# Kernel optimization log

Hardware: AMD Instinct MI355X
Metric: run time of the kernel (lower is better)

Reference implementation:

```python
import jax
import jax.numpy as jnp
from jax import lax
import numpy as np

D_MODEL = 1024
BATCH = 16
SEQ = 256
DEPTH = 4
DEC_BATCH = 4
DEC_SEQ = 2048
PAST_LEN = 256

GRID_W = 64
N_MIXERS = 3
N_POOL = len(range(0, DEPTH, N_MIXERS))
N_MLA = len(range(1, DEPTH, N_MIXERS))
N_NA = len(range(2, DEPTH, N_MIXERS))

POOL_WINDOWS = (2, 4, 8, 16)
POOL_GROUPS = len(POOL_WINDOWS)
POOL_GROUP_DIM = D_MODEL // POOL_GROUPS

MLA_HEADS = 8
QK_NOPE = 128
QK_ROPE = 64
V_HEAD = 128
Q_LORA = D_MODEL // 2
KV_LORA = D_MODEL // 4
MLA_WIDTH = MLA_HEADS * V_HEAD
MLA_SCALE = (QK_NOPE + QK_ROPE) ** -0.5

NA_HEADS = 16
NA_HEAD_DIM = 64
NA_WIDTH = NA_HEADS * NA_HEAD_DIM
NA_WIN_R = 8
NA_WIN_C = 16
NA_Q_COLS = 16
NA_K_COLS = 2 * NA_WIN_C
NA_SCALE = NA_HEAD_DIM ** -0.5

Q_BLOCK = 128
ROPE_BASE = 10000.0
LN_EPS = 1e-5
RMS_EPS = 1e-6
NEG_INF = -1e30
DEEPNORM_ALPHA = (2 * DEPTH) ** 0.25
DEEPNORM_BETA = (8 * DEPTH) ** -0.25


def layer_norm(x, g, b):
    xf = x.astype(jnp.float32)
    mu = jnp.mean(xf, -1, keepdims=True)
    var = jnp.mean(jnp.square(xf - mu), -1, keepdims=True)
    return ((xf - mu) * lax.rsqrt(var + LN_EPS) * g + b).astype(x.dtype)


def rms_norm(x, g):
    xf = x.astype(jnp.float32)
    return (xf * lax.rsqrt(jnp.mean(xf * xf, -1, keepdims=True) + RMS_EPS) * g).astype(x.dtype)


def adaln(cond, w, b):
    m = jax.nn.silu(cond) @ w + b
    return jnp.split(m[:, None, :], 3, axis=-1)


def axial_rope(x):
    L, dr = x.shape[1], x.shape[-1]
    nf = dr // 4
    inv = ROPE_BASE ** (-jnp.arange(nf, dtype=jnp.float32) / nf)
    t = jnp.arange(L)
    pos = jnp.stack([t // GRID_W, t % GRID_W], -1).astype(jnp.float32)
    ang = pos[:, :, None] * inv
    shape = (1, L) + (1,) * (x.ndim - 3) + (2, nf)
    cos = jnp.cos(ang).reshape(shape)
    sin = jnp.sin(ang).reshape(shape)
    xs = x.astype(jnp.float32).reshape(x.shape[:-1] + (2, 2 * nf))
    x1, x2 = jnp.split(xs, 2, axis=-1)
    out = jnp.concatenate([x1 * cos - x2 * sin, x1 * sin + x2 * cos], -1)
    return out.reshape(x.shape).astype(x.dtype)


def blocked_attention(q, k, v, scale):
    B, Lq, H, dk = q.shape
    nb = Lq // Q_BLOCK
    qb = q.reshape(B, nb, Q_BLOCK, H, dk).transpose(1, 0, 2, 3, 4)

    def one_block(qblk):
        s = jnp.einsum('bqhd,bkhd->bhqk', qblk, k).astype(jnp.float32) * scale
        p = jax.nn.softmax(s, axis=-1)
        return jnp.einsum('bhqk,bkhd->bqhd', p.astype(v.dtype), v)

    o = lax.map(one_block, qb)
    return o.transpose(1, 0, 2, 3, 4).reshape(B, Lq, H, v.shape[-1])


def pool_branch(h, w_in, w_grp, scale, w_out):
    u, z = jnp.split(h @ w_in, 2, axis=-1)
    B, L, _ = u.shape
    ug = u.reshape(B, L, POOL_GROUPS, POOL_GROUP_DIM).astype(jnp.float32)
    csum = jnp.concatenate([jnp.zeros_like(ug[:, :1]), jnp.cumsum(ug, axis=1)], axis=1)
    t = jnp.arange(L)[:, None]
    w = jnp.array(POOL_WINDOWS)[None, :]
    lo = jnp.clip(t - w // 2, 0, L)
    hi = jnp.clip(t + w - w // 2, 0, L)
    gi = jnp.arange(POOL_GROUPS)[None, :]
    win_sum = csum[:, hi, gi] - csum[:, lo, gi]
    cnt = (hi - lo).astype(jnp.float32)[None, :, :, None]
    mixed = (win_sum / cnt - ug).astype(h.dtype)
    mixed = jnp.einsum('blgc,gcd->blgd', mixed, w_grp).reshape(B, L, D_MODEL) * scale
    return (mixed * jax.nn.silu(z)) @ w_out


def mla_inputs(h, w_in, q_norm, w_uq, kv_norm):
    B, L, _ = h.shape
    cq, ckv, kr, z = jnp.split(h @ w_in, [Q_LORA, Q_LORA + KV_LORA, Q_LORA + KV_LORA + QK_ROPE], axis=-1)
    q = (rms_norm(cq, q_norm) @ w_uq).reshape(B, L, MLA_HEADS, QK_NOPE + QK_ROPE)
    return q, rms_norm(ckv, kv_norm), kr, z


def mla_keys_values(ckv, kr, w_ukv):
    B, L, _ = ckv.shape
    kv = (ckv @ w_ukv).reshape(B, L, MLA_HEADS, QK_NOPE + V_HEAD)
    k_nope, v = jnp.split(kv, [QK_NOPE], axis=-1)
    k = jnp.concatenate([k_nope, jnp.broadcast_to(kr[:, :, None, :], (B, L, MLA_HEADS, QK_ROPE))], axis=-1)
    return k, v


def mla_context(h, w_in, q_norm, w_uq, kv_norm, w_ukv, w_out):
    B, L, _ = h.shape
    q, ckv, kr, z = mla_inputs(h, w_in, q_norm, w_uq, kv_norm)
    k, v = mla_keys_values(ckv, kr, w_ukv)
    o = blocked_attention(q, k, v, MLA_SCALE)
    y = (o.reshape(B, L, MLA_WIDTH) * jax.nn.silu(z)) @ w_out
    return y, ckv, kr


def mla_latent(h, ckv_ctx, kr_ctx, w_in, q_norm, w_uq, kv_norm, w_ukv, w_out):
    B, L, _ = h.shape
    q, ckv, kr, z = mla_inputs(h, w_in, q_norm, w_uq, kv_norm)
    q = jnp.concatenate([q[..., :QK_NOPE], axial_rope(q[..., QK_NOPE:])], axis=-1)
    k_ctx, v_ctx = mla_keys_values(ckv_ctx, kr_ctx, w_ukv)
    k_lat, v_lat = mla_keys_values(ckv, axial_rope(kr), w_ukv)
    k = jnp.concatenate([k_ctx, k_lat], axis=1)
    v = jnp.concatenate([v_ctx, v_lat], axis=1)
    o = blocked_attention(q, k, v, MLA_SCALE)
    return (o.reshape(B, L, MLA_WIDTH) * jax.nn.silu(z)) @ w_out


def na_inputs(h, w_in):
    B, L, _ = h.shape
    q, k, v, z = jnp.split(h @ w_in, 4, axis=-1)
    shp = (B, L, NA_HEADS, NA_HEAD_DIM)
    return q.reshape(shp), k.reshape(shp), v.reshape(shp), z


def na_context(h, w_in, w_out):
    B, L, _ = h.shape
    q, k, v, z = na_inputs(h, w_in)
    o = blocked_attention(q, k, v, NA_SCALE)
    y = (o.reshape(B, L, NA_WIDTH) * jax.nn.silu(z)) @ w_out
    return y, k, v


def neighbourhood_attention(q, k, v, k_ctx, v_ctx, rpb):
    B, L, H, dh = q.shape
    rows = L // GRID_W
    kr = min(NA_WIN_R, rows)
    ncb = GRID_W // NA_Q_COLS
    qcols = np.arange(GRID_W).reshape(ncb, NA_Q_COLS)
    cstart = np.clip(qcols - NA_WIN_C // 2, 0, GRID_W - NA_WIN_C)
    bstart = np.clip(np.arange(ncb) * NA_Q_COLS - NA_WIN_C // 2, 0, GRID_W - NA_K_COLS)
    kcols = bstart[:, None] + np.arange(NA_K_COLS)
    col_valid = (kcols[:, None, :] >= cstart[:, :, None]) & (kcols[:, None, :] < cstart[:, :, None] + NA_WIN_C)
    dc_idx = np.clip(kcols[:, None, :] - qcols[:, :, None] + NA_WIN_C - 1, 0, 2 * NA_WIN_C - 2)
    qg = q.reshape(B, rows, GRID_W, H, dh).transpose(1, 0, 2, 3, 4)
    kg = k.reshape(B, rows, GRID_W, H, dh)
    vg = v.reshape(B, rows, GRID_W, H, dh)
    n_loc = kr * NA_K_COLS

    def row_block(args):
        r, q_r = args
        rs = jnp.clip(r - kr // 2, 0, rows - kr)
        kb = lax.dynamic_slice_in_dim(kg, rs, kr, axis=1)[:, :, kcols]
        vb = lax.dynamic_slice_in_dim(vg, rs, kr, axis=1)[:, :, kcols]
        qb = q_r.reshape(B, ncb, NA_Q_COLS, H, dh)
        s_loc = jnp.einsum('bjqhd,bajkhd->bhjqak', qb, kb).astype(jnp.float32) * NA_SCALE
        dr_idx = rs + jnp.arange(kr) - r + NA_WIN_R - 1
        bias = rpb[:, dr_idx[:, None, None, None], dc_idx[None]]
        s_loc = s_loc + bias.transpose(0, 2, 3, 1, 4)[None].astype(jnp.float32)
        s_loc = jnp.where(col_valid[None, None, :, :, None, :], s_loc, NEG_INF)
        s_loc = s_loc.reshape(B, H, ncb, NA_Q_COLS, n_loc)
        s_ctx = jnp.einsum('bjqhd,bchd->bhjqc', qb, k_ctx).astype(jnp.float32) * NA_SCALE
        p = jax.nn.softmax(jnp.concatenate([s_loc, s_ctx], axis=-1), axis=-1).astype(v.dtype)
        p_loc = p[..., :n_loc].reshape(B, H, ncb, NA_Q_COLS, kr, NA_K_COLS)
        o = jnp.einsum('bhjqak,bajkhd->bjqhd', p_loc, vb) + jnp.einsum('bhjqc,bchd->bjqhd', p[..., n_loc:], v_ctx)
        return o.reshape(B, GRID_W, H, dh)

    o = lax.map(row_block, (jnp.arange(rows), qg))
    return o.transpose(1, 0, 2, 3, 4).reshape(B, L, H * dh)


def na_latent(h, k_ctx, v_ctx, w_in, rpb, w_out):
    q, k, v, z = na_inputs(h, w_in)
    o = neighbourhood_attention(q, k, v, k_ctx, v_ctx, rpb)
    return (o * jax.nn.silu(z)) @ w_out


def setup_inputs(seed: int = 0) -> dict:
    key = jax.random.key(seed)
    ks = jax.random.split(key, 25)
    f32 = jnp.float32
    nrm = lambda k, shape, s=1.0: jax.random.normal(k, shape, f32) * s
    D = D_MODEL
    return {
        'x_prompt': nrm(ks[0], (BATCH, SEQ, D)),
        'x_sample': nrm(ks[1], (DEC_BATCH, DEC_SEQ, D)),
        'cache_mla_ckv': nrm(ks[2], (DEC_BATCH, N_MLA, PAST_LEN, KV_LORA)),
        'cache_mla_krope': nrm(ks[3], (DEC_BATCH, N_MLA, PAST_LEN, QK_ROPE)),
        'cache_na_k': nrm(ks[4], (DEC_BATCH, N_NA, PAST_LEN, NA_HEADS, NA_HEAD_DIM)),
        'cache_na_v': nrm(ks[5], (DEC_BATCH, N_NA, PAST_LEN, NA_HEADS, NA_HEAD_DIM)),
        'c': nrm(ks[6], (DEC_BATCH, D)),
        'c_ctx': nrm(ks[7], (D,)),
        'ada_w': nrm(ks[8], (DEPTH, D, 3 * D), 0.5 * D ** -0.5),
        'ada_b': nrm(ks[9], (DEPTH, 3 * D), 0.02),
        'ln_g': 1.0 + nrm(ks[10], (DEPTH, D), 0.02),
        'ln_b': nrm(ks[11], (DEPTH, D), 0.02),
        'pool_w_in': nrm(ks[12], (N_POOL, D, 2 * D), D ** -0.5),
        'pool_w_grp': nrm(ks[13], (N_POOL, POOL_GROUPS, POOL_GROUP_DIM, POOL_GROUP_DIM), POOL_GROUP_DIM ** -0.5),
        'pool_scale': 1.0 + nrm(ks[14], (N_POOL, D), 0.02),
        'pool_w_out': nrm(ks[15], (N_POOL, D, D), DEEPNORM_BETA * D ** -0.5),
        'mla_w_in': nrm(ks[16], (N_MLA, D, Q_LORA + KV_LORA + QK_ROPE + MLA_WIDTH), D ** -0.5),
        'mla_q_norm': 1.0 + nrm(ks[17], (N_MLA, Q_LORA), 0.02),
        'mla_w_uq': nrm(ks[18], (N_MLA, Q_LORA, MLA_HEADS * (QK_NOPE + QK_ROPE)), Q_LORA ** -0.5),
        'mla_kv_norm': 1.0 + nrm(ks[19], (N_MLA, KV_LORA), 0.02),
        'mla_w_ukv': nrm(ks[20], (N_MLA, KV_LORA, MLA_HEADS * (QK_NOPE + V_HEAD)), KV_LORA ** -0.5),
        'mla_w_out': nrm(ks[21], (N_MLA, MLA_WIDTH, D), DEEPNORM_BETA * MLA_WIDTH ** -0.5),
        'na_w_in': nrm(ks[22], (N_NA, D, 4 * NA_WIDTH), D ** -0.5),
        'na_rpb': nrm(ks[23], (N_NA, NA_HEADS, 2 * NA_WIN_R - 1, 2 * NA_WIN_C - 1), 0.1),
        'na_w_out': nrm(ks[24], (N_NA, NA_WIDTH, D), DEEPNORM_BETA * NA_WIDTH ** -0.5),
    }


def reference(x_prompt, x_sample, cache_mla_ckv, cache_mla_krope, cache_na_k, cache_na_v, c, c_ctx,
              ada_w, ada_b, ln_g, ln_b, pool_w_in, pool_w_grp, pool_scale, pool_w_out,
              mla_w_in, mla_q_norm, mla_w_uq, mla_kv_norm, mla_w_ukv, mla_w_out,
              na_w_in, na_rpb, na_w_out):
    yp = x_prompt
    ys = x_sample
# ... rest of the reference not shown
```

## Files before the change

kernel.hip:

```cpp
#include <hip/hip_runtime.h>
#include <hip/hip_cooperative_groups.h>
#include <stdint.h>
#include <string.h>
#include <stdio.h>
namespace cg = cooperative_groups;

#ifndef MULTI_LAUNCH
#define MULTI_LAUNCH 0
#endif

typedef __attribute__((ext_vector_type(8))) short bf16x8;
typedef __attribute__((ext_vector_type(4))) float f32x4;
typedef __attribute__((ext_vector_type(16))) float f32x16;
typedef __attribute__((ext_vector_type(4))) uint32_t u32x4;
typedef unsigned short u16;
#define DI __device__ __forceinline__
#define MFMA32(a, b, c) __builtin_amdgcn_mfma_f32_32x32x16_bf16((a), (b), (c), 0, 0, 0)
#define MFMA16(a, b, c) __builtin_amdgcn_mfma_f32_16x16x32_bf16((a), (b), (c), 0, 0, 0)

constexpr int TC = 4096, TL = 8192, T = 12288;
constexpr int KVR = 4096 + 4 * 2304;
constexpr float LOG2E = 1.4426950408889634f;
constexpr float ALPHA = 1.681792830507429f;
constexpr float MLA_QS = 0.07216878364870323f * LOG2E;
constexpr float NA_QS = 0.125f * LOG2E;
constexpr int SMEM_BYTES = 81920;
constexpr int NPHASE = 22;

constexpr size_t OUT_YS = 4194304, OUT_CKV = 12582912, OUT_KR = 13631488, OUT_NAK = 13893632, OUT_NAV = 18087936;

struct MatDesc { const float* src; u16* dst; int K, Nsrc, Ndst, tile0; };

struct Params {
  const float *x_prompt, *x_sample, *cache_ckv, *cache_kr, *cache_nak, *cache_nav, *c, *c_ctx, *ada_w, *ada_b, *ln_g, *ln_b;
  const float *pool_scale, *mla_q_norm, *mla_kv_norm, *na_rpb;
  float* out;
  float* mod;
  u16 *H, *SZ, *GO;
  u16 *Wpin, *Wgrp, *Wpout, *Wmin, *Wuq, *Wukv, *Wmout, *Wnin, *Wnout;
  u16 *U, *MIX, *PM;
  float* RAW; u16 *AO, *CQN, *CKVN, *KR, *Q, *KN, *VT;
  u16 *NQ, *NK, *NVT, *NAO;
  unsigned* bar;
  MatDesc mats[18];
  int nmat_tiles; int pad0;
};

DI float bf2f(u16 v) { return __uint_as_float(((uint32_t)v) << 16); }
typedef __attribute__((ext_vector_type(2))) float f32x2;
typedef __attribute__((ext_vector_type(2))) __bf16 bf16x2_t;
DI uint32_t pk2(float a, float b) { f32x2 v = {a, b}; return __builtin_bit_cast(uint32_t, __builtin_convertvector(v, bf16x2_t)); }
DI u16 f2bf(float x) { return (u16)(pk2(x, x) & 0xffffu); }
DI float silu(float v) { return v / (1.f + __expf(-v)); }
DI int cond_of(int t) { return t < TC ? 0 : 1 + ((t - TC) >> 11); }
DI int kvrow_of(int t) { return t < TC ? t : TC + ((t - TC) >> 11) * 2304 + 256 + ((t - TC) & 2047); }
DI int perm16(int key) { const int k = key & 15; return (key & ~15) | (k & 3) | ((k >> 1) & 4) | ((k << 1) & 8); }
DI float wave_sum(float v) {
#pragma unroll
  for (int o = 32; o >= 1; o >>= 1) v += __shfl_xor(v, o);
  return v;
}

#define XB_TMO      128
#define XB_XCNT(j)  (256  + 64 * (j))
#define XB_XSUB(j)  (1280 + 64 * (j))
#define XB_XGEN(j)  (2304 + 64 * (j))
#define XB_TOP      3328
#define XB_TOPGEN   3392
#define XCD_BAR_WORDS 3456
#define XB_SPIN_CAP (1u << 22)
#define LAS __attribute__((address_space(3)))
DI unsigned xb_ld(unsigned* p) { return __hip_atomic_load(p, __ATOMIC_RELAXED, __HIP_MEMORY_SCOPE_AGENT); }
DI unsigned xb_add(unsigned* p, unsigned v) { return __hip_atomic_fetch_add(p, v, __ATOMIC_RELAXED, __HIP_MEMORY_SCOPE_AGENT); }
DI unsigned xb_xcc_id() { return (unsigned)__builtin_amdgcn_s_getreg((3 << 11) | 20) & 0xFu; }
#define XB_SPIN(cond, bar) do { unsigned _sp = 0; while (cond) { __builtin_amdgcn_s_sleep(1); \
    if ((++_sp & 255u) == 0u) { if (xb_ld(&(bar)[XB_TMO])) break; if (_sp > XB_SPIN_CAP) { atomicAdd(&(bar)[XB_TMO], 1u); break; } } } } while (0)
struct XcdBarrier { unsigned* bar; unsigned x; unsigned nloc, nx; };
DI XcdBarrier xcd_barrier_post(unsigned* bar) {
  XcdBarrier b; b.bar = bar; b.x = xb_xcc_id(); b.nloc = 0u; b.nx = 0u;
  if (threadIdx.x == 0) (void)xb_add(&bar[XB_XCNT(b.x)], 1u);
  return b;
}
DI void xcd_barrier_complete(unsigned* bar, unsigned x, unsigned& nloc, unsigned& nx) {
  const unsigned G = gridDim.x * gridDim.y * gridDim.z;
  unsigned sum, cnt, mine, sp = 0u;
  for (;;) {
    sum = 0u; cnt = 0u; mine = 0u;
#pragma unroll
    for (unsigned j = 0; j < 16; ++j) { const unsigned c = xb_ld(&bar[XB_XCNT(j)]); sum += c; cnt += (c > 0u) ? 1u : 0u; mine = (j == x) ? c : mine; }
    if (sum == G) break;
    __builtin_amdgcn_s_sleep(1);
    if ((++sp & 255u) == 0u) { if (xb_ld(&bar[XB_TMO])) break; if (sp > XB_SPIN_CAP) { atomicAdd(&bar[XB_TMO], 1u); break; } }
  }
  nloc = mine > 0u ? mine : 1u; nx = cnt > 0u ? cnt : 1u;
}
DI void xcd_barrier(XcdBarrier& b) {
  asm volatile("s_waitcnt vmcnt(0)" ::: "memory");
  __syncthreads();
  unsigned nloc = b.nloc, nx = b.nx;
  if (threadIdx.x == 0) {
    unsigned* bar = b.bar;
    __builtin_amdgcn_s_waitcnt(0);
    if (nloc == 0u) { xcd_barrier_complete(bar, b.x, nloc, nx); }
    const unsigned old = xb_add(&bar[XB_XSUB(b.x)], 1u);
    const unsigned gen = old / nloc;
    if (old + 1u == (gen + 1u) * nloc) {
      __builtin_amdgcn_fence(__ATOMIC_RELEASE, "agent");
      asm volatile("s_waitcnt vmcnt(0)" ::: "memory");
      const unsigned og = xb_add(&bar[XB_TOP], 1u);
      const unsigned tg = og / nx;
      if (og + 1u == (tg + 1u) * nx) xb_add(&bar[XB_TOPGEN], 1u);
      else XB_SPIN(xb_ld(&bar[XB_TOPGEN]) == tg, bar);
      __builtin_amdgcn_fence(__ATOMIC_ACQUIRE, "agent");
      xb_add(&bar[XB_XGEN(b.x)], 1u);
      asm volatile("s_waitcnt vmcnt(0)" ::: "memory");
    } else {
      XB_SPIN(xb_ld(&bar[XB_XGEN(b.x)]) == gen, bar);
      __builtin_amdgcn_fence(__ATOMIC_ACQUIRE, "agent");
      asm volatile("s_waitcnt vmcnt(0)" ::: "memory");
    }
  }
// ... 717 lines not shown
      __builtin_amdgcn_global_load_lds((const void*)(ksrc + (size_t)(key0 + 32) * 1024), (LAS void*)(wb + 4096), 16, 0, 0);
      __builtin_amdgcn_global_load_lds((const void*)(vsrc + key0), (LAS void*)(wb + 8192), 16, 0, 0);
      __builtin_amdgcn_global_load_lds((const void*)(vsrc + (size_t)32 * 2304 + key0), (LAS void*)(wb + 8192 + 4096), 16, 0, 0);
    }
    const char* Kc = smem + (tl & 3) * 16384;
    const char* Vc = Kc + 8192;
    const bool local = tl >= 4;
    const int gr = rs0 + tl - 4;
    const int nh = local ? 1 : 2;
    for (int hh = 0; hh < nh; hh++) {
      const int koff = local ? bstart : hh * 32;
      f32x16 s0;
#pragma unroll
      for (int r = 0; r < 16; r++) s0[r] = 0.f;
      const int krow = koff + kap;
      const char* kp = Kc + krow * 128;
      const int swK = (krow >> 1) & 7;
#pragma unroll
      for (int s = 0; s < 4; s++) s0 = MFMA32(*(const bf16x8*)(kp + (((2 * s + lh) ^ swK) << 4)), qf[s], s0);
      if (local) {
        const bool rowvalid = (gr >= rsq) && (gr < rsq + 8);
        const int dr = rowvalid ? min(max(gr - qr + 7, 0), 14) : 15;
        const float* bp = bl + dr * 64 + ab;
#pragma unroll
        for (int i = 0; i < 16; i++) s0[i] += bp[16 * (i >> 3) + (i & 7)] + am[i];
      }
      float mx = s0[0];
#pragma unroll
      for (int r = 1; r < 16; r++) mx = fmaxf(mx, s0[r]);
      mx = fmaxf(mx, __shfl_xor(mx, 32));
      if (__any(mx > m + 8.f)) {
        const float mn = fmaxf(m, mx);
        const float alpha = __builtin_amdgcn_exp2f(m - mn);
        m = mn;
        l *= alpha;
#pragma unroll
        for (int d = 0; d < 2; d++)
#pragma unroll
          for (int r = 0; r < 16; r++) o[d][r] *= alpha;
      }
      float ps = 0.f;
#pragma unroll
      for (int r = 0; r < 16; r++) { s0[r] = __builtin_amdgcn_exp2f(s0[r] - m); ps += s0[r]; }
      l += ps;
      const char* vp = Vc + l31 * 128;
      const int vch = (koff >> 3) + lh;
#pragma unroll
      for (int sp = 0; sp < 2; sp++) {
        u32x4 pw;
        pw[0] = pk2(s0[8 * sp + 0], s0[8 * sp + 1]); pw[1] = pk2(s0[8 * sp + 2], s0[8 * sp + 3]);
        pw[2] = pk2(s0[8 * sp + 4], s0[8 * sp + 5]); pw[3] = pk2(s0[8 * sp + 6], s0[8 * sp + 7]);
        const bf16x8 pf = __builtin_bit_cast(bf16x8, pw);
        const int vo = ((vch + 2 * sp) ^ swV) << 4;
#pragma unroll
        for (int d = 0; d < 2; d++) o[d] = MFMA32(*(const bf16x8*)(vp + d * 32 * 128 + vo), pf, o[d]);
      }
    }
    if (tl + 3 < ntile) asm volatile("s_waitcnt vmcnt(8)" ::: "memory");
    else if (tl + 2 < ntile) asm volatile("s_waitcnt vmcnt(4)" ::: "memory");
    else asm volatile("s_waitcnt vmcnt(0)" ::: "memory");
    asm volatile("s_waitcnt lgkmcnt(0)" ::: "memory");
    __builtin_amdgcn_s_barrier();
  }
  l += __shfl_xor(l, 32);
  const float inv = 1.f / l;
  const u16* szrow = p.SZ + (size_t)t * 1024 + h * 64;
  u16* orow = p.NAO + (size_t)t * 1024 + h * 64;
#pragma unroll
  for (int d = 0; d < 2; d++)
#pragma unroll
    for (int g = 0; g < 4; g++) {
      const int d0 = d * 32 + 8 * g + 4 * lh;
      const uint2 z = *(const uint2*)(szrow + d0);
      uint2 v;
      v.x = pk2(o[d][4 * g] * inv * bf2f((u16)(z.x & 0xffff)), o[d][4 * g + 1] * inv * bf2f((u16)(z.x >> 16)));
      v.y = pk2(o[d][4 * g + 2] * inv * bf2f((u16)(z.y & 0xffff)), o[d][4 * g + 3] * inv * bf2f((u16)(z.y >> 16)));
      *(uint2*)(orow + d0) = v;
    }
}

DI void ph_prep(const Params& p, char* smem) {
  const int tid = threadIdx.x;
  const int ntr = p.nmat_tiles;
  const int ntot = ntr + 192;
  for (int tile = blockIdx.x; tile < ntot; tile += gridDim.x) {
    __syncthreads();
    if (tile >= 192) {
      const int ttile = tile - 192;
      int mi = 0;
      for (int i = 1; i < 18; i++) if (ttile >= p.mats[i].tile0) mi = i;
      const float* src = p.mats[mi].src; u16* dst = p.mats[mi].dst;
      const int K = p.mats[mi].K, Nsrc = p.mats[mi].Nsrc, Ndst = p.mats[mi].Ndst;
      const int lt = ttile - p.mats[mi].tile0;
      const int ntn = Ndst >> 6;
      const int kt = lt / ntn, nt = lt - kt * ntn;
      float* ts = (float*)smem;
#pragma unroll
      for (int i = 0; i < 4; i++) {
        const int k = i * 16 + (tid >> 4), n4 = (tid & 15) * 4, n = nt * 64 + n4;
        float4 v = {0.f, 0.f, 0.f, 0.f};
        if (n < Nsrc) v = *(const float4*)(src + (size_t)(kt * 64 + k) * Nsrc + n);
        ts[k * 65 + n4] = v.x; ts[k * 65 + n4 + 1] = v.y; ts[k * 65 + n4 + 2] = v.z; ts[k * 65 + n4 + 3] = v.w;
      }
      __syncthreads();
      const int n = tid >> 2, kc = (tid & 3) * 16;
      uint32_t w[8];
#pragma unroll
      for (int e = 0; e < 8; e++) w[e] = pk2(ts[(kc + 2 * e) * 65 + n], ts[(kc + 2 * e + 1) * 65 + n]);
      u16* dp = dst + (size_t)(nt * 64 + n) * K + kt * 64 + kc;
      uint4 v0; v0.x = w[0]; v0.y = w[1]; v0.z = w[2]; v0.w = w[3];
      uint4 v1; v1.x = w[4]; v1.y = w[5]; v1.z = w[6]; v1.w = w[7];
      *(uint4*)dp = v0; *(uint4*)(dp + 8) = v1;
    } else {
      const int at = tile;
      const int layer = at / 48, c0 = (at - layer * 48) * 64;
      float* sc = (float*)smem;
      float* red = sc + 5 * 1024;
      for (int i = tid; i < 5 * 1024; i += 256) {
        const int n = i >> 10, k = i & 1023;
        const float v = (n == 0) ? p.c_ctx[k] : p.c[(n - 1) * 1024 + k];
        sc[i] = silu(v);
      }
      __syncthreads();
      const int c4 = (tid & 15) * 4, kg = tid >> 4;
      float acc[5][4];
#pragma unroll
      for (int n = 0; n < 5; n++) { acc[n][0] = 0.f; acc[n][1] = 0.f; acc[n][2] = 0.f; acc[n][3] = 0.f; }
      const float* w = p.ada_w + (size_t)layer * 1024 * 3072 + c0 + c4;
#pragma unroll 4
      for (int kk = 0; kk < 64; kk++) {
        const int k = kg * 64 + kk;
        const float4 wv = *(const float4*)(w + (size_t)k * 3072);
#pragma unroll
        for (int n = 0; n < 5; n++) {
          const float s = sc[n * 1024 + k];
          acc[n][0] += s * wv.x; acc[n][1] += s * wv.y; acc[n][2] += s * wv.z; acc[n][3] += s * wv.w;
        }
      }
#pragma unroll
      for (int n = 0; n < 5; n++) {
        float4 r; r.x = acc[n][0]; r.y = acc[n][1]; r.z = acc[n][2]; r.w = acc[n][3];
        *(float4*)(red + (kg * 5 + n) * 64 + c4) = r;
      }
      __syncthreads();
      for (int o = tid; o < 320; o += 256) {
        const int n = o >> 6, cc = o & 63;
        float s = 0.f;
#pragma unroll
        for (int g = 0; g < 16; g++) s += red[(g * 5 + n) * 64 + cc];
        s += p.ada_b[layer * 3072 + c0 + cc];
        p.mod[(layer * 5 + n) * 3072 + c0 + cc] = s;
      }
    }
  }
}

DI void ph_h0(const Params& p) {
  for (int idx = blockIdx.x * 256 + threadIdx.x; idx < T * 128; idx += gridDim.x * 256) {
    const int t = idx >> 7, c0 = (idx & 127) * 8;
    const float* xr = (t < TC) ? p.x_prompt + (size_t)t * 1024 : p.x_sample + (size_t)(t - TC) * 1024;
    const float* md = p.mod + cond_of(t) * 3072;
    const float4 x0 = *(const float4*)(xr + c0), x1 = *(const float4*)(xr + c0 + 4);
    const float4 sh0 = *(const float4*)(md + c0), sh1 = *(const float4*)(md + c0 + 4);
    const float4 sc0 = *(const float4*)(md + 1024 + c0), sc1 = *(const float4*)(md + 1024 + c0 + 4);
    uint4 v;
    v.x = pk2(x0.x * (1.f + sc0.x) + sh0.x, x0.y * (1.f + sc0.y) + sh0.y);
    v.y = pk2(x0.z * (1.f + sc0.z) + sh0.z, x0.w * (1.f + sc0.w) + sh0.w);
    v.z = pk2(x1.x * (1.f + sc1.x) + sh1.x, x1.y * (1.f + sc1.y) + sh1.y);
    v.w = pk2(x1.z * (1.f + sc1.z) + sh1.z, x1.w * (1.f + sc1.w) + sh1.w);
    *(uint4*)(p.H + (size_t)t * 1024 + c0) = v;
  }
}

template <class Epi>
DI void gemm_phase(const u16* A, int lda, const u16* Bt, int ldb, int K, int MT, int NT, char* smem, const Epi& epi) {
  const int ntile = MT * NT;
  for (int tile = blockIdx.x; tile < ntile; tile += gridDim.x) {
    const int nt = tile / MT, mt = tile - nt * MT;
    gemm_tile<3>(A, lda, Bt, ldb, K, mt * 192, nt * 128, 0, smem, epi);
  }
}

template <class Epi>
DI void gemm_phase_st(const u16* A, int lda, const u16* Bt, int ldb, int K, int MT, int NT, char* smem, const Epi& epi) {
  const int ntile = MT * NT;
  for (int tile = blockIdx.x; tile < ntile; tile += gridDim.x) {
    const int nt = tile / MT, mt = tile - nt * MT;
    gemm_tile<3, Epi, true>(A, lda, Bt, ldb, K, mt * 192, nt * 128, 0, smem, epi);
  }
}

DI void unpack8(const u32x4& u, float* f) {
  f[0] = __uint_as_float(u[0] << 16); f[1] = __uint_as_float(u[0] & 0xffff0000u);
  f[2] = __uint_as_float(u[1] << 16); f[3] = __uint_as_float(u[1] & 0xffff0000u);
  f[4] = __uint_as_float(u[2] << 16); f[5] = __uint_as_float(u[2] & 0xffff0000u);
  f[6] = __uint_as_float(u[3] << 16); f[7] = __uint_as_float(u[3] & 0xffff0000u);
}
template <int HW>
DI void mix_item(const Params& p, int rpair) {
  const int lane = threadIdx.x & 63;
  constexpr int g = (HW == 1) ? 0 : (HW == 2) ? 1 : (HW == 4) ? 2 : 3;
  constexpr int NR = 8 + 2 * HW;
  const int c0 = (g * 32 + (lane & 31)) * 8;
  const int t0 = (rpair * 2 + (lane >> 5)) * 8;
  int s0, L, tt0;
  if (t0 < TC) { s0 = t0 & ~255; tt0 = t0 & 255; L = 256; } else { s0 = TC + ((t0 - TC) & ~2047); tt0 = (t0 - TC) & 2047; L = 2048; }
  u32x4 rows[NR];
#pragma unroll
  for (int r = 0; r < NR; r++) {
    const int tt = tt0 - HW + r;
    u32x4 v = {0u, 0u, 0u, 0u};
    if (tt >= 0 && tt < L) v = *(const u32x4*)(p.U + (size_t)(s0 + tt) * 1024 + c0);
    rows[r] = v;
  }
  float sum[8];
#pragma unroll
  for (int k = 0; k < 8; k++) sum[k] = 0.f;
#pragma unroll
  for (int r = 0; r < 2 * HW; r++) {
    float f[8]; unpack8(rows[r], f);
#pragma unroll
    for (int k = 0; k < 8; k++) sum[k] += f[k];
  }
#pragma unroll
  for (int e = 0; e < 8; e++) {
    const int tt = tt0 + e;
    const int lo = max(tt - HW, 0), hi = min(tt + HW, L);
    const float ic = 1.f / (float)(hi - lo);
    float own[8]; unpack8(rows[e + HW], own);
    u32x4 v;
    v[0] = pk2(sum[0] * ic - own[0], sum[1] * ic - own[1]);
    v[1] = pk2(sum[2] * ic - own[2], sum[3] * ic - own[3]);
    v[2] = pk2(sum[4] * ic - own[4], sum[5] * ic - own[5]);
    v[3] = pk2(sum[6] * ic - own[6], sum[7] * ic - own[7]);
    *(u32x4*)(p.MIX + (size_t)(s0 + tt) * 1024 + c0) = v;
    if (e < 7) {
      float fo[8], fi[8]; unpack8(rows[e], fo); unpack8(rows[e + 2 * HW], fi);
#pragma unroll
      for (int k = 0; k < 8; k++) sum[k] += fi[k] - fo[k];
    }
  }
}
DI void ph_mix(const Params& p) {
  const int wid = threadIdx.x >> 6;
  for (int item = blockIdx.x * 4 + wid; item < 768 * 4; item += gridDim.x * 4) {
    const int rpair = item >> 2, g = item & 3;
    if (g == 0) mix_item<1>(p, rpair);
    else if (g == 1) mix_item<2>(p, rpair);
    else if (g == 2) mix_item<4>(p, rpair);
    else mix_item<8>(p, rpair);
  }
}

DI void ph_pool_g2(const Params& p, int j, char* smem) {
  EpiPoolG2 epi{p.PM, p.SZ, p.pool_scale + j * 1024};
  for (int tile = blockIdx.x; tile < 64 * 8; tile += gridDim.x) {
    const int gn = tile / 64, mt = tile - gn * 64;
    const int g = gn >> 1, ns = gn & 1;
    gemm_tile<3>(p.MIX + g * 256, 1024, p.Wgrp + (size_t)(j * 4 + g) * 65536, 256, 256, mt * 192, ns * 128, g * 256, smem, epi);
  }
}

DI void ph_ln(const Params& p, int layer) {
  const int lane = threadIdx.x & 63, wid = threadIdx.x >> 6;
  const float* g = p.ln_g + layer * 1024;
  const float* bb = p.ln_b + layer * 1024;
  const int nw = gridDim.x * 4;
  for (int row0 = blockIdx.x * 4 + wid; row0 < T; row0 += 2 * nw) {
    const int row1 = row0 + nw;
    const bool has1 = row1 < T;
    const int r1 = has1 ? row1 : row0;
    float* xr0 = p.out + (size_t)row0 * 1024;
    float* xr1 = p.out + (size_t)r1 * 1024;
    const float* xi0 = (layer > 0) ? xr0 : ((row0 < TC) ? p.x_prompt + (size_t)row0 * 1024 : p.x_sample + (size_t)(row0 - TC) * 1024);
    const float* xi1 = (layer > 0) ? xr1 : ((r1 < TC) ? p.x_prompt + (size_t)r1 * 1024 : p.x_sample + (size_t)(r1 - TC) * 1024);
    float4 v0[4], v1[4];
#pragma unroll
    for (int i = 0; i < 4; i++) {
      v0[i] = *(const float4*)(xi0 + i * 256 + lane * 4); v1[i] = *(const float4*)(xi1 + i * 256 + lane * 4);
      const uint2 g0 = *(const uint2*)(p.GO + (size_t)row0 * 1024 + i * 256 + lane * 4);
      const uint2 g1 = *(const uint2*)(p.GO + (size_t)r1 * 1024 + i * 256 + lane * 4);
      v0[i].x = ALPHA * v0[i].x + bf2f((u16)(g0.x & 0xffff)); v0[i].y = ALPHA * v0[i].y + bf2f((u16)(g0.x >> 16));
      v0[i].z = ALPHA * v0[i].z + bf2f((u16)(g0.y & 0xffff)); v0[i].w = ALPHA * v0[i].w + bf2f((u16)(g0.y >> 16));
      v1[i].x = ALPHA * v1[i].x + bf2f((u16)(g1.x & 0xffff)); v1[i].y = ALPHA * v1[i].y + bf2f((u16)(g1.x >> 16));
      v1[i].z = ALPHA * v1[i].z + bf2f((u16)(g1.y & 0xffff)); v1[i].w = ALPHA * v1[i].w + bf2f((u16)(g1.y >> 16));
    }
    float s0 = 0.f, s1 = 0.f;
#pragma unroll
    for (int i = 0; i < 4; i++) { s0 += v0[i].x + v0[i].y + v0[i].z + v0[i].w; s1 += v1[i].x + v1[i].y + v1[i].z + v1[i].w; }
    const float mu0 = wave_sum(s0) * (1.f / 1024.f), mu1 = wave_sum(s1) * (1.f / 1024.f);
    float q0 = 0.f, q1 = 0.f;
#pragma unroll
    for (int i = 0; i < 4; i++) {
      v0[i].x -= mu0; v0[i].y -= mu0; v0[i].z -= mu0; v0[i].w -= mu0;
      v1[i].x -= mu1; v1[i].y -= mu1; v1[i].z -= mu1; v1[i].w -= mu1;
      q0 += v0[i].x * v0[i].x + v0[i].y * v0[i].y + v0[i].z * v0[i].z + v0[i].w * v0[i].w;
      q1 += v1[i].x * v1[i].x + v1[i].y * v1[i].y + v1[i].z * v1[i].z + v1[i].w * v1[i].w;
    }
    const float rs0 = rsqrtf(wave_sum(q0) * (1.f / 1024.f) + 1e-5f);
    const float rs1 = rsqrtf(wave_sum(q1) * (1.f / 1024.f) + 1e-5f);
    const float* md0 = p.mod + ((layer + 1) * 5 + cond_of(row0)) * 3072;
    const float* md1 = p.mod + ((layer + 1) * 5 + cond_of(has1 ? row1 : row0)) * 3072;
#pragma unroll
    for (int i = 0; i < 4; i++) {
      const int cc = i * 256 + lane * 4;
      const float4 gg = *(const float4*)(g + cc), be = *(const float4*)(bb + cc);
      float4 y0, y1;
      y0.x = v0[i].x * rs0 * gg.x + be.x; y0.y = v0[i].y * rs0 * gg.y + be.y; y0.z = v0[i].z * rs0 * gg.z + be.z; y0.w = v0[i].w * rs0 * gg.w + be.w;
      y1.x = v1[i].x * rs1 * gg.x + be.x; y1.y = v1[i].y * rs1 * gg.y + be.y; y1.z = v1[i].z * rs1 * gg.z + be.z; y1.w = v1[i].w * rs1 * gg.w + be.w;
      *(float4*)(xr0 + cc) = y0;
      if (has1) *(float4*)(xr1 + cc) = y1;
      if (layer < 3) {
        const float4 sh0 = *(const float4*)(md0 + cc), sc0 = *(const float4*)(md0 + 1024 + cc);
        const float4 sh1 = *(const float4*)(md1 + cc), sc1 = *(const float4*)(md1 + 1024 + cc);
        uint2 h0, h1;
        h0.x = pk2(y0.x * (1.f + sc0.x) + sh0.x, y0.y * (1.f + sc0.y) + sh0.y);
        h0.y = pk2(y0.z * (1.f + sc0.z) + sh0.z, y0.w * (1.f + sc0.w) + sh0.w);
        h1.x = pk2(y1.x * (1.f + sc1.x) + sh1.x, y1.y * (1.f + sc1.y) + sh1.y);
        h1.y = pk2(y1.z * (1.f + sc1.z) + sh1.z, y1.w * (1.f + sc1.w) + sh1.w);
        *(uint2*)(p.H + (size_t)row0 * 1024 + cc) = h0;
        if (has1) *(uint2*)(p.H + (size_t)row1 * 1024 + cc) = h1;
      }
    }
  }
}

DI void ph_mla_norm(const Params& p) {
  const int lane = threadIdx.x & 63, wid = threadIdx.x >> 6;
  for (int row = blockIdx.x * 4 + wid; row < T + 1024; row += gridDim.x * 4) {
    if (row < T) {
      const float* rr = p.RAW + (size_t)row * 768;
      const float4 a0 = *(const float4*)(rr + lane * 8), a1 = *(const float4*)(rr + lane * 8 + 4);
      const float4 k0 = *(const float4*)(rr + 512 + lane * 4);
// ... 39 lines not shown
  for (int kt = k0; kt < kend; kt += kstep) {
    const int nt = kt / 104, mt = kt - nt * 104;
    gemm_tile<2, EpiMlaKV, true>(p.CKVN, 256, p.Wukv, 256, 256, mt * 128, nt * 128, 0, smem, ekv);
  }
}

DI void ph_mla_attn(const Params& p, char* smem) {
  const int wid = threadIdx.x >> 6, l31 = threadIdx.x & 31;
  for (int u = blockIdx.x; u < 768; u += gridDim.x) {
    int t0, kvrow0, nkeys, Lk, h; size_t vbase;
    if (u < 512) {
      const int xcd = u & 7, slot = u >> 3; const int pair = xcd * 4 + (slot >> 4); const int qb = slot & 15;
      const int b = pair >> 3; h = pair & 7;
      t0 = TC + b * 2048 + qb * 128 + wid * 32; kvrow0 = TC + b * 2304; nkeys = 2304; Lk = 2304;
      vbase = (size_t)16 * 8 * 128 * 256 + (size_t)b * (8 * 128 * 2304) + (size_t)h * 128 * 2304;
    } else {
      const int v = u - 512; const int b = v >> 4; h = (v >> 1) & 7; const int qb = v & 1;
      t0 = b * 256 + qb * 128 + wid * 32; kvrow0 = b * 256; nkeys = 256; Lk = 256;
      vbase = (size_t)b * (8 * 128 * 256) + (size_t)h * 128 * 256;
    }
    const int t = t0 + l31;
    attn_dense_block<8, 4, 4>(smem, p.Q + (size_t)t * 1536 + h * 192, p.KN + (size_t)kvrow0 * 1024 + h * 128, 1024,
                             p.KR + (size_t)kvrow0 * 64, p.VT + vbase, Lk, nkeys,
                             p.SZ + (size_t)t * 1024 + h * 128, p.AO + (size_t)t * 1024 + h * 128);
  }
}

DI void ph_na_g1(const Params& p, char* smem) {
  EpiNaG1 epi{p.NQ, p.NK, p.NVT, p.SZ, p.out + OUT_NAK, p.out + OUT_NAV};
  const int n1 = 64 * 32;
  for (int tile = blockIdx.x; tile < n1 + 64; tile += gridDim.x) {
    if (tile < n1) {
      const int nt = tile / 64, mt = tile - nt * 64;
      gemm_tile<3, EpiNaG1, true>(p.H, 1024, p.Wnin, 1024, 1024, mt * 192, nt * 128, 0, smem, epi);
    } else {
      const int ct = tile - n1;
      const int b = ct >> 4, p0 = (ct & 15) * 16;
      const int c4 = threadIdx.x * 4;
      const size_t kvb = (size_t)TC + b * 2304;
      u16* vtb = p.NVT + (size_t)16 * 1024 * 256 + (size_t)b * (1024 * 2304);
      float vv[4][16];
#pragma unroll
      for (int i = 0; i < 16; i++) {
        const size_t src = ((size_t)(b * 256 + p0 + i)) * 1024 + c4;
        const float4 k = *(const float4*)(p.cache_nak + src);
        uint2 kv; kv.x = pk2(k.x, k.y); kv.y = pk2(k.z, k.w);
        *(uint2*)(p.NK + (kvb + p0 + i) * 1024 + c4) = kv;
        const float4 v = *(const float4*)(p.cache_nav + src);
        vv[0][i] = v.x; vv[1][i] = v.y; vv[2][i] = v.z; vv[3][i] = v.w;
      }
#pragma unroll
      for (int e = 0; e < 4; e++) {
        uint4 w0, w1;
        w0.x = pk2(vv[e][0], vv[e][1]); w0.y = pk2(vv[e][2], vv[e][3]); w0.z = pk2(vv[e][4], vv[e][5]); w0.w = pk2(vv[e][6], vv[e][7]);
        w1.x = pk2(vv[e][8], vv[e][9]); w1.y = pk2(vv[e][10], vv[e][11]); w1.z = pk2(vv[e][12], vv[e][13]); w1.w = pk2(vv[e][14], vv[e][15]);
        u16* dp = vtb + (size_t)(c4 + e) * 2304 + p0;
        *(uint4*)dp = w0; *(uint4*)(dp + 8) = w1;
      }
    }
  }
}

DI void ph_na_attn(const Params& p, char* smem) {
  const int wid = threadIdx.x >> 6, l31 = threadIdx.x & 31;
  for (int u = blockIdx.x; u < 1024 + 512; u += gridDim.x) {
    if (u < 1024) {
      const int xcd = u & 7, slot = u >> 3;
      const int pair = xcd * 8 + (slot >> 4), rpair = slot & 15;
      attn_na_block(p, smem, pair >> 4, pair & 15, rpair);
    } else {
      const int v = u - 1024;
      const int b = v >> 5, h = (v >> 1) & 15, qb = v & 1;
      const int t = b * 256 + qb * 128 + wid * 32 + l31;
      attn_dense_block<4, 0, 2>(smem, p.NQ + (size_t)t * 1024 + h * 64, p.NK + (size_t)(b * 256) * 1024 + h * 64, 1024, nullptr,
                               p.NVT + (size_t)b * (1024 * 256) + (size_t)h * 64 * 256, 256, 256,
                               p.SZ + (size_t)t * 1024 + h * 64, p.NAO + (size_t)t * 1024 + h * 64);
    }
  }
}

template <int ph>
DI void run_phase(const Params& p, char* smem) {
  if constexpr (ph == 0) ph_prep(p, smem);
  else if constexpr (ph == 1) ph_h0(p);
  else if constexpr (ph == 2 || ph == 17) {
    constexpr int j = (ph == 2) ? 0 : 1;
    EpiPoolG1 e{p.U, p.SZ};
    gemm_phase(p.H, 1024, p.Wpin + (size_t)j * 2048 * 1024, 1024, 1024, 64, 16, smem, e);
  }
  else if constexpr (ph == 3 || ph == 18) ph_mix(p);
  else if constexpr (ph == 4 || ph == 19) ph_pool_g2(p, (ph == 4) ? 0 : 1, smem);
  else if constexpr (ph == 5) {
    EpiG3 e{p.GO, p.mod};
    gemm_phase_st(p.PM, 1024, p.Wpout, 1024, 1024, 64, 8, smem, e);
  }
  else if constexpr (ph == 20) {
    EpiG3 e{p.GO, p.mod + 3 * 5 * 3072};
    gemm_phase_st(p.PM, 1024, p.Wpout + (size_t)1024 * 1024, 1024, 1024, 64, 8, smem, e);
  }
  else if constexpr (ph == 6) ph_ln(p, 0);
  else if constexpr (ph == 21) ph_ln(p, 3);
  else if constexpr (ph == 7) {
    EpiMlaG1 e{p.RAW, p.KR, p.SZ, p.out + OUT_KR};
    gemm_phase(p.H, 1024, p.Wmin, 1024, 1024, 64, 15, smem, e);
  }
  else if constexpr (ph == 8) ph_mla_norm(p);
  else if constexpr (ph == 9) ph_mla_g2(p, smem);
  else if constexpr (ph == 10) ph_mla_attn(p, smem);
  else if constexpr (ph == 11) {
    EpiG3 e{p.GO, p.mod + 1 * 5 * 3072};
    gemm_phase_st(p.AO, 1024, p.Wmout, 1024, 1024, 64, 8, smem, e);
  }
  else if constexpr (ph == 12) ph_ln(p, 1);
  else if constexpr (ph == 13) ph_na_g1(p, smem);
  else if constexpr (ph == 14) ph_na_attn(p, smem);
  else if constexpr (ph == 15) {
    EpiG3 e{p.GO, p.mod + 2 * 5 * 3072};
    gemm_phase_st(p.NAO, 1024, p.Wnout, 1024, 1024, 64, 8, smem, e);
  }
  else if constexpr (ph == 16) ph_ln(p, 2);
}

#define RUN_PH(n) if (ph_lo <= (n) && (n) < ph_hi) { run_phase<n>(p, smem); if ((n) + 1 < ph_hi) xcd_barrier(xb); }

__global__ void __launch_bounds__(256, 2) mega(Params p, int ph_lo, int ph_hi) {
  __shared__ __attribute__((aligned(16))) char smem[SMEM_BYTES];
  if (ph_lo < 0) { cg::this_grid().sync(); return; }
  const bool multi = (ph_hi - ph_lo) > 1;
  XcdBarrier xb; xb.bar = p.bar; xb.x = 0; xb.nloc = 0u; xb.nx = 0u;
  if (multi) xb = xcd_barrier_post(p.bar);
  RUN_PH(0) RUN_PH(1) RUN_PH(2) RUN_PH(3) RUN_PH(4) RUN_PH(5) RUN_PH(6) RUN_PH(7) RUN_PH(8) RUN_PH(9) RUN_PH(10)
  RUN_PH(11) RUN_PH(12) RUN_PH(13) RUN_PH(14) RUN_PH(15) RUN_PH(16) RUN_PH(17) RUN_PH(18) RUN_PH(19) RUN_PH(20) RUN_PH(21)
}

extern "C" void kernel_launch(void* const* d_in, const int* in_sizes, int n_in, void* d_out, int out_size, void* d_ws, size_t ws_size,
                              hipStream_t stream) {
  Params p;
  memset(&p, 0, sizeof(p));
  const float* const* in = (const float* const*)d_in;
  p.x_prompt = in[0]; p.x_sample = in[1]; p.cache_ckv = in[2]; p.cache_kr = in[3]; p.cache_nak = in[4]; p.cache_nav = in[5];
  p.c = in[6]; p.c_ctx = in[7]; p.ada_w = in[8]; p.ada_b = in[9]; p.ln_g = in[10]; p.ln_b = in[11];
  const float* pool_w_in = in[12]; const float* pool_w_grp = in[13]; p.pool_scale = in[14]; const float* pool_w_out = in[15];
  const float* mla_w_in = in[16]; p.mla_q_norm = in[17]; const float* mla_w_uq = in[18]; p.mla_kv_norm = in[19];
  const float* mla_w_ukv = in[20]; const float* mla_w_out = in[21]; const float* na_w_in = in[22]; p.na_rpb = in[23];
  const float* na_w_out = in[24];
  p.out = (float*)d_out;

  char* ws = (char*)d_ws;
  size_t off = 0;
  auto take = [&](size_t bytes) { char* r = ws + off; off += (bytes + 255) & ~(size_t)255; return r; };
  p.bar = (unsigned*)take(XCD_BAR_WORDS * 4);
  p.mod = (float*)take((size_t)4 * 5 * 3072 * 4);
  p.Wpin = (u16*)take((size_t)2 * 2048 * 1024 * 2);
  p.Wgrp = (u16*)take((size_t)8 * 65536 * 2);
  p.Wpout = (u16*)take((size_t)2 * 1024 * 1024 * 2);
  p.Wmin = (u16*)take((size_t)1920 * 1024 * 2);
  p.Wuq = (u16*)take((size_t)1536 * 512 * 2);
  p.Wukv = (u16*)take((size_t)2048 * 256 * 2);
  p.Wmout = (u16*)take((size_t)1024 * 1024 * 2);
  p.Wnin = (u16*)take((size_t)4096 * 1024 * 2);
  p.Wnout = (u16*)take((size_t)1024 * 1024 * 2);
  p.H = (u16*)take((size_t)T * 1024 * 2);
  p.SZ = (u16*)take((size_t)T * 1024 * 2);
  p.GO = (u16*)take((size_t)T * 1024 * 2);
  const size_t arena0 = off;
  p.U = (u16*)take((size_t)T * 1024 * 2);
  p.MIX = (u16*)take((size_t)T * 1024 * 2);
  p.PM = (u16*)take((size_t)T * 1024 * 2);
  off = arena0;
  p.RAW = (float*)take((size_t)T * 768 * 4);
  p.AO = (u16*)p.RAW;
  p.CQN = (u16*)take((size_t)T * 512 * 2);
  p.CKVN = (u16*)take((size_t)KVR * 256 * 2);
  p.KR = (u16*)take((size_t)KVR * 64 * 2);
  p.Q = (u16*)take((size_t)T * 1536 * 2);
  p.KN = (u16*)take((size_t)KVR * 1024 * 2);
  p.VT = (u16*)take((size_t)KVR * 1024 * 2);
  off = arena0;
  p.NQ = (u16*)take((size_t)T * 1024 * 2);
  p.NK = (u16*)take((size_t)KVR * 1024 * 2);
  p.NVT = (u16*)take((size_t)KVR * 1024 * 2);
  p.NAO = (u16*)take((size_t)T * 1024 * 2);

  int nm = 0, tiles = 0;
  auto add = [&](const float* src, u16* dst, int K, int Nsrc, int Ndst) {
    p.mats[nm].src = src; p.mats[nm].dst = dst; p.mats[nm].K = K; p.mats[nm].Nsrc = Nsrc; p.mats[nm].Ndst = Ndst; p.mats[nm].tile0 = tiles;
    tiles += (K / 64) * (Ndst / 64); nm++;
  };
  for (int j = 0; j < 2; j++) add(pool_w_in + (size_t)j * 1024 * 2048, p.Wpin + (size_t)j * 2048 * 1024, 1024, 2048, 2048);
  for (int j = 0; j < 8; j++) add(pool_w_grp + (size_t)j * 65536, p.Wgrp + (size_t)j * 65536, 256, 256, 256);
  for (int j = 0; j < 2; j++) add(pool_w_out + (size_t)j * 1024 * 1024, p.Wpout + (size_t)j * 1024 * 1024, 1024, 1024, 1024);
  add(mla_w_in, p.Wmin, 1024, 1856, 1920);
  add(mla_w_uq, p.Wuq, 512, 1536, 1536);
  add(mla_w_ukv, p.Wukv, 256, 2048, 2048);
  add(mla_w_out, p.Wmout, 1024, 1024, 1024);
  add(na_w_in, p.Wnin, 1024, 4096, 4096);
  add(na_w_out, p.Wnout, 1024, 1024, 1024);
  p.nmat_tiles = tiles;

  (void)hipMemsetAsync(p.bar, 0, XCD_BAR_WORDS * 4, stream);
#if MULTI_LAUNCH
  for (int ph = 0; ph < NPHASE; ph++) hipLaunchKernelGGL(mega, dim3(512), dim3(256), 0, stream, p, ph, ph + 1);
#else
  static int grid_blocks = 0;
  if (!grid_blocks) {
    int dev = 0, cus = 0, per_cu = 0;
    hipGetDevice(&dev);
    hipDeviceGetAttribute(&cus, hipDeviceAttributeMultiprocessorCount, dev);
    hipOccupancyMaxActiveBlocksPerMultiprocessor(&per_cu, mega, 256, 0);
    if (per_cu > 2) per_cu = 2;
    if (per_cu < 1) per_cu = 1;
    grid_blocks = cus * per_cu;
  }
  int lo = 0, hi = NPHASE;
  void* args[] = {&p, &lo, &hi};
  hipError_t e = hipLaunchCooperativeKernel((void*)mega, dim3(grid_blocks), dim3(256), args, 0, stream);
  if (e != hipSuccess) fprintf(stderr, "cooperative launch failed: %s (grid %d)\n", hipGetErrorString(e), grid_blocks);
#endif
}
```

Before: 1.091 ms.

## Fold pooling group projection into input weights and drop pool_g2 phase

```diff
diff --git a/kernel.hip b/kernel.hip
--- a/kernel.hip
+++ b/kernel.hip
@@ -29,14 +29,15 @@
 
 constexpr size_t OUT_YS = 4194304, OUT_CKV = 12582912, OUT_KR = 13631488, OUT_NAK = 13893632, OUT_NAV = 18087936;
 
-struct MatDesc { const float* src; u16* dst; int K, Nsrc, Ndst, tile0; };
+struct MatDesc { const float* src; u16* dst; int K, Nsrc, Ndst, tile0, ld, pad; };
 
 struct Params {
   const float *x_prompt, *x_sample, *cache_ckv, *cache_kr, *cache_nak, *cache_nav, *c, *c_ctx, *ada_w, *ada_b, *ln_g, *ln_b;
   const float *pool_scale, *mla_q_norm, *mla_kv_norm, *na_rpb;
   float* out;
   float* mod;
-  u16 *H, *SZ, *GO;
+  u16 *H, *SZ, *GO, *WinU;
+  const float* pool_w_in;
   u16 *Wpin, *Wgrp, *Wpout, *Wmin, *Wuq, *Wukv, *Wmout, *Wnin, *Wnout;
   u16 *U, *MIX, *PM;
   float* RAW; u16 *AO, *CQN, *CKVN, *KR, *Q, *KN, *VT;
@@ -920,15 +921,26 @@
 DI void ph_prep(const Params& p, char* smem) {
   const int tid = threadIdx.x;
   const int ntr = p.nmat_tiles;
-  const int ntot = ntr + 192;
+  const int ntot = ntr + 192 + 128;
   for (int tile = blockIdx.x; tile < ntot; tile += gridDim.x) {
     __syncthreads();
-    if (tile >= 192) {
-      const int ttile = tile - 192;
+    if (tile >= 192 && tile < 320) {
+      const int ct = tile - 192, j = ct >> 6, r0 = (ct & 63) * 16;
+      const float* sp = p.pool_w_in + (size_t)j * 1024 * 2048 + (size_t)r0 * 2048 + tid * 4;
+      u16* dp = p.WinU + (size_t)j * 1024 * 1024 + (size_t)r0 * 1024 + tid * 4;
+#pragma unroll 4
+      for (int r = 0; r < 16; r++) {
+        const float4 v = *(const float4*)(sp + (size_t)r * 2048);
+        uint2 w; w.x = pk2(v.x, v.y); w.y = pk2(v.z, v.w);
+        *(uint2*)(dp + (size_t)r * 1024) = w;
+      }
+    } else if (tile >= 320) {
+      const int ttile = tile - 320;
       int mi = 0;
       for (int i = 1; i < 18; i++) if (ttile >= p.mats[i].tile0) mi = i;
       const float* src = p.mats[mi].src; u16* dst = p.mats[mi].dst;
       const int K = p.mats[mi].K, Nsrc = p.mats[mi].Nsrc, Ndst = p.mats[mi].Ndst;
+      const int ldsrc = p.mats[mi].ld;
       const int lt = ttile - p.mats[mi].tile0;
       const int ntn = Ndst >> 6;
       const int kt = lt / ntn, nt = lt - kt * ntn;
@@ -937,7 +949,7 @@
       for (int i = 0; i < 4; i++) {
         const int k = i * 16 + (tid >> 4), n4 = (tid & 15) * 4, n = nt * 64 + n4;
         float4 v = {0.f, 0.f, 0.f, 0.f};
-        if (n < Nsrc) v = *(const float4*)(src + (size_t)(kt * 64 + k) * Nsrc + n);
+        if (n < Nsrc) v = *(const float4*)(src + (size_t)(kt * 64 + k) * ldsrc + n);
         ts[k * 65 + n4] = v.x; ts[k * 65 + n4 + 1] = v.y; ts[k * 65 + n4 + 2] = v.z; ts[k * 65 + n4 + 3] = v.w;
       }
       __syncthreads();
@@ -1010,6 +1022,25 @@
   }
 }
 
+struct EpiFold {
+  u16* dst;
+  DI void operator()(int m, int nb, int lh, const f32x16& a) const {
+#pragma unroll
+    for (int g = 0; g < 4; g++) {
+      uint2 v; v.x = pk2(a[4 * g], a[4 * g + 1]); v.y = pk2(a[4 * g + 2], a[4 * g + 3]);
+      *(uint2*)(dst + (size_t)m * 1024 + nb + 8 * g + 4 * lh) = v;
+    }
+  }
+};
+DI void ph_fold(const Params& p, char* smem) {
+  for (int tile = blockIdx.x; tile < 128; tile += gridDim.x) {
+    const int jg = tile >> 4, mt = (tile >> 3) & 1, nt = tile & 7;
+    const int j = jg >> 2, g = jg & 3;
+    EpiFold e{p.Wpin + (size_t)j * 2048 * 1024 + (size_t)(g * 256) * 1024};
+    gemm_tile<2>(p.Wgrp + (size_t)jg * 65536, 256, p.WinU + (size_t)j * 1024 * 1024 + g * 256, 1024, 256, mt * 128, nt * 128, 0, smem, e);
+  }
+}
+
 template <class Epi>
 DI void gemm_phase(const u16* A, int lda, const u16* Bt, int ldb, int K, int MT, int NT, char* smem, const Epi& epi) {
   const int ntile = MT * NT;
@@ -1035,7 +1066,7 @@
   f[6] = __uint_as_float(u[3] << 16); f[7] = __uint_as_float(u[3] & 0xffff0000u);
 }
 template <int HW>
-DI void mix_item(const Params& p, int rpair) {
+DI void mix_item(const Params& p, int rpair, const float* scale) {
   const int lane = threadIdx.x & 63;
   constexpr int g = (HW == 1) ? 0 : (HW == 2) ? 1 : (HW == 4) ? 2 : 3;
   constexpr int NR = 8 + 2 * HW;
@@ -1051,6 +1082,8 @@
     if (tt >= 0 && tt < L) v = *(const u32x4*)(p.U + (size_t)(s0 + tt) * 1024 + c0);
     rows[r] = v;
   }
+  float sc8[8];
+  { const float4 a = *(const float4*)(scale + c0), b = *(const float4*)(scale + c0 + 4); sc8[0] = a.x; sc8[1] = a.y; sc8[2] = a.z; sc8[3] = a.w; sc8[4] = b.x; sc8[5] = b.y; sc8[6] = b.z; sc8[7] = b.w; }
   float sum[8];
 #pragma unroll
   for (int k = 0; k < 8; k++) sum[k] = 0.f;
@@ -1066,12 +1099,13 @@
     const int lo = max(tt - HW, 0), hi = min(tt + HW, L);
     const float ic = 1.f / (float)(hi - lo);
     float own[8]; unpack8(rows[e + HW], own);
+    float zz[8]; unpack8(*(const u32x4*)(p.SZ + (size_t)(s0 + tt) * 1024 + c0), zz);
     u32x4 v;
-    v[0] = pk2(sum[0] * ic - own[0], sum[1] * ic - own[1]);
-    v[1] = pk2(sum[2] * ic - own[2], sum[3] * ic - own[3]);
-    v[2] = pk2(sum[4] * ic - own[4], sum[5] * ic - own[5]);
-    v[3] = pk2(sum[6] * ic - own[6], sum[7] * ic - own[7]);
-    *(u32x4*)(p.MIX + (size_t)(s0 + tt) * 1024 + c0) = v;
+    v[0] = pk2((sum[0] * ic - own[0]) * sc8[0] * zz[0], (sum[1] * ic - own[1]) * sc8[1] * zz[1]);
+    v[1] = pk2((sum[2] * ic - own[2]) * sc8[2] * zz[2], (sum[3] * ic - own[3]) * sc8[3] * zz[3]);
+    v[2] = pk2((sum[4] * ic - own[4]) * sc8[4] * zz[4], (sum[5] * ic - own[5]) * sc8[5] * zz[5]);
+    v[3] = pk2((sum[6] * ic - own[6]) * sc8[6] * zz[6], (sum[7] * ic - own[7]) * sc8[7] * zz[7]);
+    *(u32x4*)(p.PM + (size_t)(s0 + tt) * 1024 + c0) = v;
     if (e < 7) {
       float fo[8], fi[8]; unpack8(rows[e], fo); unpack8(rows[e + 2 * HW], fi);
 #pragma unroll
@@ -1079,14 +1113,15 @@
     }
   }
 }
-DI void ph_mix(const Params& p) {
+DI void ph_mix(const Params& p, int j) {
   const int wid = threadIdx.x >> 6;
+  const float* scale = p.pool_scale + j * 1024;
   for (int item = blockIdx.x * 4 + wid; item < 768 * 4; item += gridDim.x * 4) {
     const int rpair = item >> 2, g = item & 3;
-    if (g == 0) mix_item<1>(p, rpair);
-    else if (g == 1) mix_item<2>(p, rpair);
-    else if (g == 2) mix_item<4>(p, rpair);
-    else mix_item<8>(p, rpair);
+    if (g == 0) mix_item<1>(p, rpair, scale);
+    else if (g == 1) mix_item<2>(p, rpair, scale);
+    else if (g == 2) mix_item<4>(p, rpair, scale);
+    else mix_item<8>(p, rpair, scale);
   }
 }
 
@@ -1292,14 +1327,13 @@
 template <int ph>
 DI void run_phase(const Params& p, char* smem) {
   if constexpr (ph == 0) ph_prep(p, smem);
-  else if constexpr (ph == 1) ph_h0(p);
+  else if constexpr (ph == 1) { ph_h0(p); ph_fold(p, smem); }
   else if constexpr (ph == 2 || ph == 17) {
     constexpr int j = (ph == 2) ? 0 : 1;
     EpiPoolG1 e{p.U, p.SZ};
     gemm_phase(p.H, 1024, p.Wpin + (size_t)j * 2048 * 1024, 1024, 1024, 64, 16, smem, e);
   }
-  else if constexpr (ph == 3 || ph == 18) ph_mix(p);
-  else if constexpr (ph == 4 || ph == 19) ph_pool_g2(p, (ph == 4) ? 0 : 1, smem);
+  else if constexpr (ph == 3 || ph == 18) ph_mix(p, (ph == 3) ? 0 : 1);
   else if constexpr (ph == 5) {
     EpiG3 e{p.GO, p.mod};
     gemm_phase_st(p.PM, 1024, p.Wpout, 1024, 1024, 64, 8, smem, e);
@@ -1339,8 +1373,8 @@
   const bool multi = (ph_hi - ph_lo) > 1;
   XcdBarrier xb; xb.bar = p.bar; xb.x = 0; xb.nloc = 0u; xb.nx = 0u;
   if (multi) xb = xcd_barrier_post(p.bar);
-  RUN_PH(0) RUN_PH(1) RUN_PH(2) RUN_PH(3) RUN_PH(4) RUN_PH(5) RUN_PH(6) RUN_PH(7) RUN_PH(8) RUN_PH(9) RUN_PH(10)
-  RUN_PH(11) RUN_PH(12) RUN_PH(13) RUN_PH(14) RUN_PH(15) RUN_PH(16) RUN_PH(17) RUN_PH(18) RUN_PH(19) RUN_PH(20) RUN_PH(21)
+  RUN_PH(0) RUN_PH(1) RUN_PH(2) RUN_PH(3) RUN_PH(5) RUN_PH(6) RUN_PH(7) RUN_PH(8) RUN_PH(9) RUN_PH(10)
+  RUN_PH(11) RUN_PH(12) RUN_PH(13) RUN_PH(14) RUN_PH(15) RUN_PH(16) RUN_PH(17) RUN_PH(18) RUN_PH(20) RUN_PH(21)
 }
 
 extern "C" void kernel_launch(void* const* d_in, const int* in_sizes, int n_in, void* d_out, int out_size, void* d_ws, size_t ws_size,
@@ -1373,6 +1407,8 @@
   p.H = (u16*)take((size_t)T * 1024 * 2);
   p.SZ = (u16*)take((size_t)T * 1024 * 2);
   p.GO = (u16*)take((size_t)T * 1024 * 2);
+  p.WinU = (u16*)take((size_t)2 * 1024 * 1024 * 2);
+  p.pool_w_in = pool_w_in;
   const size_t arena0 = off;
   p.U = (u16*)take((size_t)T * 1024 * 2);
   p.MIX = (u16*)take((size_t)T * 1024 * 2);
@@ -1393,11 +1429,11 @@
   p.NAO = (u16*)take((size_t)T * 1024 * 2);
 
   int nm = 0, tiles = 0;
-  auto add = [&](const float* src, u16* dst, int K, int Nsrc, int Ndst) {
-    p.mats[nm].src = src; p.mats[nm].dst = dst; p.mats[nm].K = K; p.mats[nm].Nsrc = Nsrc; p.mats[nm].Ndst = Ndst; p.mats[nm].tile0 = tiles;
+  auto add = [&](const float* src, u16* dst, int K, int Nsrc, int Ndst, int ld = 0) {
+    p.mats[nm].src = src; p.mats[nm].dst = dst; p.mats[nm].K = K; p.mats[nm].Nsrc = Nsrc; p.mats[nm].Ndst = Ndst; p.mats[nm].tile0 = tiles; p.mats[nm].ld = ld ? ld : Nsrc;
     tiles += (K / 64) * (Ndst / 64); nm++;
   };
-  for (int j = 0; j < 2; j++) add(pool_w_in + (size_t)j * 1024 * 2048, p.Wpin + (size_t)j * 2048 * 1024, 1024, 2048, 2048);
+  for (int j = 0; j < 2; j++) add(pool_w_in + (size_t)j * 1024 * 2048 + 1024, p.Wpin + (size_t)j * 2048 * 1024 + (size_t)1024 * 1024, 1024, 1024, 1024, 2048);
   for (int j = 0; j < 8; j++) add(pool_w_grp + (size_t)j * 65536, p.Wgrp + (size_t)j * 65536, 256, 256, 256);
   for (int j = 0; j < 2; j++) add(pool_w_out + (size_t)j * 1024 * 1024, p.Wpout + (size_t)j * 1024 * 1024, 1024, 1024, 1024);
   add(mla_w_in, p.Wmin, 1024, 1856, 1920);
```

After: 1.043 ms. 4.4% less time.
